# Optimization experiments

Measured on AMD Instinct MI355X. Metric: run time of the kernel, lower is better.

Reference implementation:

```python
import jax, jax.numpy as jnp
from jax import lax
import numpy as np

D_MODEL = 1024
BATCH = 2
SEQ = 8192
DEPTH = 4

GRID_W = 64
CTX_LEN = 256

DEEPNORM_ALPHA = (2 * DEPTH) ** 0.25
DEEPNORM_BETA = (8 * DEPTH) ** -0.25
LN_EPS = 1e-6

N_EVEN = (DEPTH + 1) // 2
N_ODD = DEPTH // 2

GLA_HEADS = 4
GLA_DK = 64
GLA_DV = 128
GLA_QK_W = GLA_HEADS * GLA_DK
GLA_V_W = GLA_HEADS * GLA_DV
GLA_GATE_RANK = 16
GLA_TAU = 16.0
GLA_CHUNK = 64

MLA_HEADS = 8
MLA_NOPE = 64
MLA_ROPE = 32
MLA_V = 64
MLA_Q_RANK = 256
MLA_KV_RANK = 128
MLA_V_W = MLA_HEADS * MLA_V
MLA_SCALE = (MLA_NOPE + MLA_ROPE) ** -0.5
ROPE_BASE = 10000.0
Q_BLOCK = 128

FNET_GROUPS = 4
FNET_GROUP_CH = 128
FNET_W = FNET_GROUPS * FNET_GROUP_CH

SGU_GROUPS = 4
SGU_GROUP_CH = 128
SGU_W = SGU_GROUPS * SGU_GROUP_CH
SGU_CHUNK = 128

EVEN_IN_SIZES = (GLA_QK_W, GLA_QK_W, GLA_V_W, 2 * GLA_GATE_RANK, GLA_V_W,
                 MLA_Q_RANK, MLA_KV_RANK, MLA_ROPE, MLA_V_W)
ODD_IN_SIZES = (FNET_W, FNET_W, SGU_W, SGU_W, SGU_W)
EVEN_OUT_IN = GLA_V_W + MLA_V_W
ODD_OUT_IN = FNET_W + SGU_W


def split_cols(z, sizes):
    idx = np.cumsum(sizes)[:-1].tolist()
    return jnp.split(z, idx, axis=-1)


def layer_norm(x, g=None, b=None):
    xf = x.astype(jnp.float32)
    xc = xf - jnp.mean(xf, -1, keepdims=True)
    y = xc * lax.rsqrt(jnp.mean(xc * xc, -1, keepdims=True) + LN_EPS)
    if g is not None:
        y = y * g.astype(jnp.float32) + b.astype(jnp.float32)
    return y.astype(x.dtype)


def rms_norm(x, g):
    xf = x.astype(jnp.float32)
    y = xf * lax.rsqrt(jnp.mean(xf * xf, -1, keepdims=True) + LN_EPS)
    return (y * g.astype(jnp.float32)).astype(x.dtype)


def ada_mod(cond, w, b):
    m = jnp.dot(jax.nn.silu(cond), w) + b
    return jnp.split(m, 3, axis=-1)


def modulate(x, shift, scale):
    return layer_norm(x) * (1 + scale[..., None, :]) + shift[..., None, :]


def axial_rope_angles(n):
    rows = n // GRID_W
    row = jnp.repeat(jnp.arange(rows, dtype=jnp.float32), GRID_W)
    col = (jnp.arange(n) % GRID_W).astype(jnp.float32)
    n_freq = MLA_ROPE // 4
    inv = ROPE_BASE ** (-jnp.arange(n_freq, dtype=jnp.float32) / n_freq)
    ang = jnp.concatenate([row[:, None] * inv, col[:, None] * inv], -1)
    return jnp.cos(ang), jnp.sin(ang)


def apply_rope(x, cos, sin):
    xf = x.astype(jnp.float32)
    x1, x2 = jnp.split(xf, 2, axis=-1)
    return jnp.concatenate([x1 * cos - x2 * sin, x1 * sin + x2 * cos], -1).astype(x.dtype)


def gla_q(q):
    B, n, _ = q.shape
    return q.astype(jnp.float32).reshape(B, n, GLA_HEADS, GLA_DK) * GLA_DK ** -0.5


def gla_kvg(k, v, lr, w2, b):
    B, n, _ = k.shape
    heads = lambda a, d: a.astype(jnp.float32).reshape(B, n, GLA_HEADS, d)
    lr_dirs = jnp.split(lr.astype(jnp.float32), 2, axis=-1)
    g = tuple(
        heads(jax.nn.log_sigmoid(jnp.einsum('bnr,re->bne', lr_dirs[d], w2[d].astype(jnp.float32))
                                 + b[d].astype(jnp.float32)) / GLA_TAU, GLA_DK)
        for d in range(2))
    return heads(k, GLA_DK), heads(v, GLA_DV), g


def gla_chunk_scan(q, k, v, g, s0):
    B, n, H, _ = q.shape
    nc = n // GLA_CHUNK
    chunk = lambda a: a.reshape(B, nc, GLA_CHUNK, H, a.shape[-1])
    q, k, v, g = chunk(q), chunk(k), chunk(v), chunk(g)
    b = jnp.cumsum(g, axis=2)
    b_mid = b[:, :, GLA_CHUNK // 2 - 1:GLA_CHUNK // 2]
    b_end = b[:, :, -1:]
    att = jnp.einsum('bcthk,bcshk->bchts', q * jnp.exp(b - b_mid), k * jnp.exp(b_mid - b))
    tri = jnp.tril(jnp.ones((GLA_CHUNK, GLA_CHUNK), dtype=bool))
    o = jnp.einsum('bchts,bcshv->bcthv', jnp.where(tri, att, 0.0), v)
    ds = jnp.einsum('bcshk,bcshv->bchkv', k * jnp.exp(b_end - b), v)
    decay = jnp.exp(b_end[:, :, 0])

    def step(s, inp):
        d, dsc = inp
        return d[..., None] * s + dsc, s

    s_last, s_start = lax.scan(step, s0, (jnp.moveaxis(decay, 1, 0), jnp.moveaxis(ds, 1, 0)))
    o = o + jnp.einsum('bcthk,cbhkv->bcthv', q * jnp.exp(b), s_start)
    return o.reshape(B, n, H, v.shape[-1]), s_last


def gla_final_state(k, v, g):
    bc = jnp.cumsum(g, axis=1)
    return jnp.einsum('bshk,bshv->bhkv', k * jnp.exp(bc[:, -1:] - bc), v)


def gla_bidir(q_l, k_l, v_l, g_l, k_c, v_c, g_c, q_c):
    B, _, H, _ = k_c.shape
    ident = lambda a: a
    rev = lambda a: a[:, ::-1]
    o_l, o_c = 0.0, 0.0
    for d, order in ((0, ident), (1, rev)):
        if q_c is None:
            s_c = gla_final_state(order(k_c), order(v_c), order(g_c[d]))
        else:
            s0 = jnp.zeros((B, H, GLA_DK, GLA_DV), jnp.float32)
            oc, s_c = gla_chunk_scan(order(q_c), order(k_c), order(v_c), order(g_c[d]), s0)
            o_c = o_c + order(oc)
        ol, _ = gla_chunk_scan(order(q_l), order(k_l), order(v_l), order(g_l[d]), s_c)
        o_l = o_l + order(ol)
    return o_l, (o_c if q_c is not None else None)


def mla_q(cq, q_norm_g, w_uq, rope):
    B, n, _ = cq.shape
    q = jnp.einsum('bnr,re->bne', rms_norm(cq, q_norm_g), w_uq).reshape(B, n, MLA_HEADS, MLA_NOPE + MLA_ROPE)
    q_nope, q_rope = q[..., :MLA_NOPE], q[..., MLA_NOPE:]
    if rope is not None:
        q_rope = apply_rope(q_rope, rope[0][:, None, :], rope[1][:, None, :])
    return q_nope, q_rope


def mla_kv(ckv, kr, kv_norm_g, w_ukv, rope):
    B, n, _ = ckv.shape
    kv = jnp.einsum('bnr,re->bne', rms_norm(ckv, kv_norm_g), w_ukv).reshape(B, n, MLA_HEADS, MLA_NOPE + MLA_V)
    if rope is not None:
        kr = apply_rope(kr, rope[0], rope[1])
    return kv[..., :MLA_NOPE], kr, kv[..., MLA_NOPE:]


def mla_attend(q_nope, q_rope, k_nope, k_rope, v):
    s = (jnp.einsum('bqhd,bkhd->bhqk', q_nope, k_nope, preferred_element_type=jnp.float32)
         + jnp.einsum('bqhr,bkr->bhqk', q_rope, k_rope, preferred_element_type=jnp.float32)) * MLA_SCALE
    p = jax.nn.softmax(s, axis=-1).astype(v.dtype)
    return jnp.einsum('bhqk,bkhd->bqhd', p, v)


def mla_latent_blocks(q_nope, q_rope, k_nope, k_rope, v):
    B, n = q_nope.shape[:2]
    nb = n // Q_BLOCK
    blocks = lambda a: jnp.moveaxis(a.reshape(B, nb, Q_BLOCK, *a.shape[2:]), 1, 0)
    o = lax.map(lambda qs: mla_attend(qs[0], qs[1], k_nope, k_rope, v), (blocks(q_nope), blocks(q_rope)))
    return jnp.moveaxis(o, 0, 1).reshape(B, n, MLA_V_W)


def even_mixer(h_lat, h_ctx, need_ctx_out, rope, w_in, gla_w2, gla_b, gla_norm_g,
               q_norm_g, w_uq, kv_norm_g, w_ukv, w_out):
    B, n, _ = h_lat.shape
    L = h_ctx.shape[1]
    proj = lambda h: split_cols(jnp.einsum('bnd,de->bne', h, w_in), EVEN_IN_SIZES)
    gq_l, gk_l, gv_l, glr_l, gg_l, cq_l, ckv_l, kr_l, mg_l = proj(h_lat)
    gq_c, gk_c, gv_c, glr_c, gg_c, cq_c, ckv_c, kr_c, mg_c = proj(h_ctx)

    k_l, v_l, g_l = gla_kvg(gk_l, gv_l, glr_l, gla_w2, gla_b)
    k_c, v_c, g_c = gla_kvg(gk_c, gv_c, glr_c, gla_w2, gla_b)
    o_gl, o_gc = gla_bidir(gla_q(gq_l), k_l, v_l, g_l, k_c, v_c, g_c,
                           gla_q(gq_c) if need_ctx_out else None)
    y_gla = rms_norm(o_gl, gla_norm_g).reshape(B, n, GLA_V_W).astype(h_lat.dtype) * jax.nn.silu(gg_l)

    kn_c, krot_c, vm_c = mla_kv(ckv_c, kr_c, kv_norm_g, w_ukv, None)
    kn_l, krot_l, vm_l = mla_kv(ckv_l, kr_l, kv_norm_g, w_ukv, rope)
    qn_l, qr_l = mla_q(cq_l, q_norm_g, w_uq, rope)
    o_ml = mla_latent_blocks(qn_l, qr_l,
                             jnp.concatenate([kn_c, kn_l], 1),
                             jnp.concatenate([krot_c, krot_l], 1),
                             jnp.concatenate([vm_c, vm_l], 1))
    y_mla = o_ml * jax.nn.silu(mg_l)
    y_lat = jnp.einsum('bne,ed->bnd', jnp.concatenate([y_gla, y_mla], -1), w_out)

    y_ctx = None
    if need_ctx_out:
        yg_c = rms_norm(o_gc, gla_norm_g).reshape(B, L, GLA_V_W).astype(h_ctx.dtype) * jax.nn.silu(gg_c)
        qn_c, qr_c = mla_q(cq_c, q_norm_g, w_uq, None)
        ym_c = mla_attend(qn_c, qr_c, kn_c, krot_c, vm_c).reshape(B, L, MLA_V_W) * jax.nn.silu(mg_c)
        y_ctx = jnp.einsum('bne,ed->bnd', jnp.concatenate([yg_c, ym_c], -1), w_out)
    return y_lat, y_ctx


def odd_mixer(h, w_in, sgu_w, sgu_b, w_out):
    B, n, _ = h.shape
    f, f_gate, u, v, s_gate = split_cols(jnp.einsum('bnd,de->bne', h, w_in), ODD_IN_SIZES)
    fg = f.astype(jnp.float32).reshape(B, n, FNET_GROUPS, FNET_GROUP_CH)
    fr = jnp.fft.fft2(fg, axes=(1, 3), norm='ortho').real.reshape(B, n, FNET_W).astype(h.dtype)
    y_f = fr * jax.nn.silu(f_gate)
    u = jax.nn.gelu(u, approximate=False)
    vg = layer_norm(jax.nn.gelu(v, approximate=False).reshape(B, n // SGU_CHUNK, SGU_CHUNK, SGU_GROUPS, SGU_GROUP_CH))
    sv = jnp.einsum('gts,bcsgd->bctgd', sgu_w, vg) + sgu_b.T[:, :, None]
    y_s = u * sv.reshape(B, n, SGU_W) * jax.nn.silu(s_gate)
    return jnp.einsum('bne,ed->bnd', jnp.concatenate([y_f, y_s], -1), w_out)


def setup_inputs(seed: int = 0) -> dict:
    key = jax.random.key(seed)
    ks = iter(jax.random.split(key, 24))
    nrm = lambda shape, scale: jax.random.normal(next(ks), shape, jnp.float32) * scale
    D = D_MODEL
    return {
        "x": nrm((BATCH, SEQ, D), 1.0),
        "c": nrm((BATCH, D), 1.0),
        "ctx": nrm((BATCH, CTX_LEN, D), 1.0),
        "c_ctx": nrm((D,), 1.0),
        "ada_w": nrm((DEPTH, D, 3 * D), D ** -0.5),
        "ada_b": nrm((DEPTH, 3 * D), 0.02),
        "post_ln_g": 1.0 + nrm((DEPTH, D), 0.02),
        "post_ln_b": nrm((DEPTH, D), 0.02),
        "even_w_in": nrm((N_EVEN, D, sum(EVEN_IN_SIZES)), D ** -0.5),
        "gla_w2": nrm((N_EVEN, 2, GLA_GATE_RANK, GLA_QK_W), GLA_GATE_RANK ** -0.5),
        "gla_b": nrm((N_EVEN, 2, GLA_QK_W), 0.1),
        "gla_norm_g": 1.0 + nrm((N_EVEN, GLA_DV), 0.02),
        "mla_q_norm_g": 1.0 + nrm((N_EVEN, MLA_Q_RANK), 0.02),
        "mla_w_uq": nrm((N_EVEN, MLA_Q_RANK, MLA_HEADS * (MLA_NOPE + MLA_ROPE)), MLA_Q_RANK ** -0.5),
        "mla_kv_norm_g": 1.0 + nrm((N_EVEN, MLA_KV_RANK), 0.02),
# ... rest of the reference not shown
```

## Files before the change

### kernel.hip

```cpp
#include <hip/hip_runtime.h>
#include <hip/hip_cooperative_groups.h>
#include <cstdio>
#include <cstdint>
namespace cg = cooperative_groups;

typedef unsigned short bf16;
using bf16x8 = __attribute__((ext_vector_type(8))) short;
using f32x4 = __attribute__((ext_vector_type(4))) float;
using u32x4 = __attribute__((ext_vector_type(4))) unsigned;
using u32x2 = __attribute__((ext_vector_type(2))) unsigned;
using f32x16 = __attribute__((ext_vector_type(16))) float;
using s16x4 = __attribute__((ext_vector_type(4))) short;
typedef __bf16 hwbf16x2 __attribute__((ext_vector_type(2)));
#define MFMA32(a, b, c) __builtin_amdgcn_mfma_f32_32x32x16_bf16((a), (b), (c), 0, 0, 0)
#define DI __device__ __forceinline__
#define NT 256
#ifndef PROBE
#define PROBE 0
#endif

constexpr int D = 1024, NB = 2, S = 8192, L = 256, T = S + L;
constexpr int MLAT = NB * S, MCTX = NB * L, MT = MLAT + MCTX;
constexpr int LDP = 2560;
constexpr float ALPHA = 1.6817928305074290f;
// ... 10 lines not shown
constexpr size_t WS_TAB = al(WS_WL + (size_t)13 * 1024 * 1024);
constexpr size_t WS_HY  = al(WS_TAB + (size_t)2 * 1024 * 1024);
constexpr size_t WS_P   = al(WS_HY + (size_t)MT * D * 2);
constexpr size_t WS_U   = al(WS_P + (size_t)MT * LDP * 2);
constexpr size_t WS_Q   = WS_U;
constexpr size_t WS_QC  = al(WS_Q + (size_t)NB * 8 * S * 96 * 2);
constexpr size_t WS_K   = al(WS_QC + (size_t)NB * 8 * L * 96 * 2);
constexpr size_t WS_VT  = al(WS_K + (size_t)NB * 8 * T * 96 * 2);
constexpr size_t WS_G   = al(WS_VT + (size_t)NB * 8 * 64 * T * 2);
constexpr size_t WS_DEC = al(WS_G + (size_t)4 * 132 * 4 * 8192 * 2);
static_assert(WS_DEC + (size_t)4 * 132 * 4 * 64 * 4 <= WS_G + (size_t)MT * 512 * 6, "DS/DEC");
constexpr size_t WS_OG  = al(WS_G + (size_t)MT * 512 * 2);
constexpr size_t WS_END_EVEN = al(WS_OG + (size_t)MT * 512 * 4);
constexpr size_t WS_ZN  = WS_U;
constexpr size_t WS_VG  = al(WS_ZN + (size_t)MT * 1024 * 2);
constexpr size_t WS_ZT  = WS_U;
constexpr size_t WS_ZTC = al(WS_ZT + (size_t)NB * 512 * 128 * 128 * 2);
constexpr size_t WS_UT  = al(WS_ZTC + (size_t)NB * 512 * 512 * 2);
constexpr size_t WS_VGT = al(WS_UT + (size_t)NB * 64 * 512 * 256 * 2);
constexpr size_t WS_END_ODD = al(WS_VGT + (size_t)528 * 128 * 128 * 2);
constexpr size_t WS_END = WS_END_EVEN > WS_END_ODD ? WS_END_EVEN : WS_END_ODD;
static_assert(WS_END <= (size_t)256 * 1024 * 1024, "workspace");
constexpr size_t WL_IN = 0, WL_OUT = (size_t)2560 * 1024 * 2, WL_UQ = WL_OUT + (size_t)1024 * 1024 * 2, WL_UKV = WL_UQ + (size_t)768 * 256 * 2,
                 WL_SGU = WL_UKV + (size_t)1024 * 128 * 2, WL_END = WL_SGU + (size_t)4 * 128 * 128 * 2;
constexpr size_t WL_W2F = (size_t)8448 * 1024;
static_assert(WL_END <= WL_W2F && WL_W2F + (size_t)8192 * 256 * 2 <= (size_t)13 * 1024 * 1024, "WL");
constexpr size_t TBB_CS128 = (size_t)1280 * 1024, TBB_W1 = TBB_CS128 + 256 * 128 * 2, TBB_W256 = TBB_W1 + 128 * 128 * 2, TBB_END = TBB_W256 + 256 * 512 * 2;
static_assert(TBB_END <= (size_t)2 * 1024 * 1024, "TAB");
constexpr int TB_C128 = 0, TB_S128 = 128, TB_C8K = 256, TB_S8K = 256 + 8192, TB_ROPE = 256 + 16384;

struct Params {
  const float *x, *c, *ctx, *c_ctx, *ada_w, *ada_b, *post_g, *post_b, *even_w_in, *gla_w2, *gla_b, *gla_norm_g,
      *q_norm_g, *w_uq, *kv_norm_g, *w_ukv, *even_w_out, *odd_w_in, *sgu_w, *sgu_b, *odd_w_out;
  float* out; unsigned char* ws;
};

DI int otid() { int t = threadIdx.x; asm volatile("" : "+v"(t)); return t; }
DI float bf2f(bf16 v) { return __uint_as_float(((unsigned)v) << 16); }
DI bf16 f2bf(float f) { unsigned u = __float_as_uint(f); u += 0x7fffu + ((u >> 16) & 1u); return (bf16)(u >> 16); }
DI float silu(float x) { return x * __builtin_amdgcn_rcpf(1.f + __expf(-x)); }
DI float erf_as(float x) {
  const float ax = fabsf(x);
  const float t = __builtin_amdgcn_rcpf(1.f + 0.3275911f * ax);
  const float poly = t * (0.254829592f + t * (-0.284496736f + t * (1.421413741f + t * (-1.453152027f + t * 1.061405429f))));
  const float y = 1.f - poly * __builtin_amdgcn_exp2f(-1.4426950408889634f * ax * ax);
  return copysignf(y, x);
}
DI float gelu(float x) { return 0.5f * x * (1.f + erf_as(x * 0.70710678118654752f)); }
DI float logsigmoid(float z) { return fminf(z, 0.f) - log1pf(__expf(-fabsf(z))); }
DI float logsigmoid_fast(float z) { return -0.6931471805599453f * __builtin_amdgcn_logf(1.f + __builtin_amdgcn_exp2f(-1.4426950408889634f * fmaxf(z, -80.f))); }
template <int CTRL> DI float dpp_add(float v) { return v + __builtin_bit_cast(float, __builtin_amdgcn_update_dpp(0, __builtin_bit_cast(int, v), CTRL, 0xf, 0xf, false)); }
DI float wave_sum(float v) {
  v = dpp_add<0x128>(v); v = dpp_add<0x124>(v); v = dpp_add<0x122>(v); v = dpp_add<0x121>(v);
  v += __shfl_xor(v, 16);
  const unsigned u = __float_as_uint(v);
  auto r = __builtin_amdgcn_permlane32_swap(u, u, false, false);
  return __uint_as_float(r[0]) + __uint_as_float(r[1]);
}
DI int mod_row(int row) { return row < MLAT ? (row >> 13) : 2; }

struct Ctx {
  Params p;
  float* sm;
  DI float* MOD() const { return (float*)(p.ws + WS_MOD); }
  DI float* XC() const { return (float*)(p.ws + WS_XC); }
  DI float* TAB() const { return (float*)(p.ws + WS_TAB); }
  DI bf16* WL() const { return (bf16*)(p.ws + WS_WL); }
  DI bf16* HY() const { return (bf16*)(p.ws + WS_HY); }
  DI bf16* P() const { return (bf16*)(p.ws + WS_P); }
  DI bf16* Q() const { return (bf16*)(p.ws + WS_Q); }
  DI bf16* QC() const { return (bf16*)(p.ws + WS_QC); }
  DI bf16* K() const { return (bf16*)(p.ws + WS_K); }
  DI bf16* VT() const { return (bf16*)(p.ws + WS_VT); }
  DI bf16* G() const { return (bf16*)(p.ws + WS_G); }
  DI float* DEC() const { return (float*)(p.ws + WS_DEC); }
  DI bf16* ZT() const { return (bf16*)(p.ws + WS_ZT); }
  DI bf16* ZTC() const { return (bf16*)(p.ws + WS_ZTC); }
  DI bf16* UT() const { return (bf16*)(p.ws + WS_UT); }
  DI bf16* VGT() const { return (bf16*)(p.ws + WS_VGT); }
  DI float* xrow(int row) const { return row < MLAT ? p.out + (size_t)row * D : XC() + (size_t)(row - MLAT) * D; }
  DI const float* xin(int row) const { return row < MLAT ? p.x + (size_t)row * D : p.ctx + (size_t)(row - MLAT) * D; }
};

DI void phase_prologue(const Ctx& c) {
  const Params& p = c.p;
  const int tid = otid();
  for (int i = tid; i < 3072; i += NT) { const float v = (i < 2048) ? p.c[i] : p.c_ctx[i - 2048]; c.sm[i] = silu(v); }
  __syncthreads();
  for (int item = blockIdx.x; item < 4 * 12 * 16; item += gridDim.x) {
    const int l = item / 192, rem = item % 192, cb = rem >> 4, ks = rem & 15, col = cb * 256 + tid;
    const float* w = p.ada_w + ((size_t)l * D + ks * 64) * 3072 + col;
    float a0 = 0.f, a1 = 0.f, a2 = 0.f;
#pragma unroll 8
    for (int d = 0; d < 64; ++d) { const float wv = w[(size_t)d * 3072]; a0 += c.sm[ks * 64 + d] * wv; a1 += c.sm[1024 + ks * 64 + d] * wv; a2 += c.sm[2048 + ks * 64 + d] * wv; }
    if (ks == 0) { const float bb = p.ada_b[l * 3072 + col]; a0 += bb; a1 += bb; a2 += bb; }
    atomicAdd(c.MOD() + (l * 3 + 0) * 3072 + col, a0); atomicAdd(c.MOD() + (l * 3 + 1) * 3072 + col, a1); atomicAdd(c.MOD() + (l * 3 + 2) * 3072 + col, a2);
  }
  __syncthreads();
  const int gt = blockIdx.x * NT + tid, gs = gridDim.x * NT;
  for (int i = gt; i < 8192 * 16; i += gs) {
    const int t = i >> 4, f = i & 15;
    const float pos = (f < 8) ? (float)(t >> 6) : (float)(t & 63);
    const float inv = powf(10000.f, -(float)(f & 7) / 8.f);
    const float ang = pos * inv;
    c.TAB()[TB_ROPE + i * 2] = cosf(ang); c.TAB()[TB_ROPE + i * 2 + 1] = sinf(ang);
  }
  {
    bf16* cs128 = (bf16*)((unsigned char*)c.TAB() + TBB_CS128);
    for (int i = gt; i < 256 * 128; i += gs) { const int n = i >> 7, cc = i & 127, ri = n >> 7, j = n & 127; float sv, cv; { const float fr_ = (float)((j * cc) & 127) / 128.f; sv = __builtin_amdgcn_sinf(fr_); cv = __builtin_amdgcn_cosf(fr_); } cs128[i] = f2bf(ri ? -sv : cv); }
    bf16* w1 = (bf16*)((unsigned char*)c.TAB() + TBB_W1);
    for (int i = gt; i < 128 * 128; i += gs) {
      const int n = i >> 7, k = i & 127, ro = n >> 6, k1 = n & 63, ri = k >> 6, t1 = k & 63; float sv, cv; { const float fr_ = (float)((k1 * t1) & 63) / 64.f; sv = __builtin_amdgcn_sinf(fr_); cv = __builtin_amdgcn_cosf(fr_); }
      w1[i] = f2bf(ro == ri ? cv : (ro ? -sv : sv));
    }
    bf16* w256 = (bf16*)((unsigned char*)c.TAB() + TBB_W256);
    for (int i = gt; i < 256 * 512; i += gs) { const int k = i >> 9, kk = i & 511, ri = kk >> 8, t = kk & 255; float sv, cv; { const float fr_ = (float)((k * t) & 255) / 256.f; sv = __builtin_amdgcn_sinf(fr_); cv = __builtin_amdgcn_cosf(fr_); } w256[i] = f2bf(ri ? sv : cv); }
    bf16* w2f = c.WL() + WL_W2F / 2;
    for (int i = gt; i < 8192 * 256; i += gs) { const int k = i >> 8, kk = i & 255, ri = kk >> 7, t2 = kk & 127; float sv, cv; { const float fr_ = (float)((k * t2) & 8191) / 8192.f; sv = __builtin_amdgcn_sinf(fr_); cv = __builtin_amdgcn_cosf(fr_); } w2f[i] = f2bf(ri ? sv : cv); }
  }
}

DI void ln_row(const Ctx& c, int row, int l_post, int l_next, int lane) {
  const Params& p = c.p;
    const bool lat = row < MLAT;
    const bool do_post = (l_post >= 0) && (lat || l_post <= 1);
    const bool do_h = (l_next >= 0) && (lat || l_next <= 2);
    if (!do_post && !do_h) return;
    if (l_post >= 0 && !do_post) return;
    const float* src = (l_post < 0) ? c.xin(row) : c.xrow(row);
    float v[16];
#pragma unroll
    for (int i = 0; i < 4; ++i) { const float4 t = *(const float4*)(src + i * 256 + lane * 4); v[i * 4] = t.x; v[i * 4 + 1] = t.y; v[i * 4 + 2] = t.z; v[i * 4 + 3] = t.w; }
    if (do_post) {
      float s = 0.f;
#pragma unroll
      for (int i = 0; i < 16; ++i) s += v[i];
      const float mean = wave_sum(s) * (1.f / D);
      float q = 0.f;
#pragma unroll
      for (int i = 0; i < 16; ++i) { v[i] -= mean; q += v[i] * v[i]; }
      const float rstd = rsqrtf(wave_sum(q) * (1.f / D) + LN_EPS);
      float* dst = c.xrow(row);
#pragma unroll
      for (int i = 0; i < 4; ++i) {
        const int col = i * 256 + lane * 4;
        const float4 g = *(const float4*)(p.post_g + l_post * D + col), b = *(const float4*)(p.post_b + l_post * D + col);
        v[i * 4] = v[i * 4] * rstd * g.x + b.x; v[i * 4 + 1] = v[i * 4 + 1] * rstd * g.y + b.y;
        v[i * 4 + 2] = v[i * 4 + 2] * rstd * g.z + b.z; v[i * 4 + 3] = v[i * 4 + 3] * rstd * g.w + b.w;
        *(float4*)(dst + col) = make_float4(v[i * 4], v[i * 4 + 1], v[i * 4 + 2], v[i * 4 + 3]);
      }
    }
    if (do_h) {
      float s = 0.f;
#pragma unroll
      for (int i = 0; i < 16; ++i) s += v[i];
      const float mean = wave_sum(s) * (1.f / D);
      float q = 0.f;
#pragma unroll
      for (int i = 0; i < 16; ++i) { v[i] -= mean; q += v[i] * v[i]; }
      const float rstd = rsqrtf(wave_sum(q) * (1.f / D) + LN_EPS);
      const float* md = c.MOD() + (l_next * 3 + mod_row(row)) * 3072;
      bf16* dst = c.HY() + (size_t)row * D;
#pragma unroll
      for (int i = 0; i < 4; ++i) {
        const int col = i * 256 + lane * 4;
        const float4 sh = *(const float4*)(md + col), sc = *(const float4*)(md + 1024 + col);
        const float h0 = v[i * 4] * rstd * (1.f + sc.x) + sh.x, h1 = v[i * 4 + 1] * rstd * (1.f + sc.y) + sh.y;
        const float h2 = v[i * 4 + 2] * rstd * (1.f + sc.z) + sh.z, h3 = v[i * 4 + 3] * rstd * (1.f + sc.w) + sh.w;
        uint2 pk; pk.x = (unsigned)f2bf(h0) | ((unsigned)f2bf(h1) << 16); pk.y = (unsigned)f2bf(h2) | ((unsigned)f2bf(h3) << 16);
        *(uint2*)(dst + col) = pk;
      }
    }
}
DI void phase_ln(const Ctx& c, int l_post, int l_next) {
  const int tid = otid(), lane = tid & 63;
  const int wv = (blockIdx.x * NT + tid) >> 6, nw = (gridDim.x * NT) >> 6;
  for (int row = wv; row < MT; row += 2 * nw) { ln_row(c, row, l_post, l_next, lane); if (row + nw < MT) ln_row(c, row + nw, l_post, l_next, lane); }
}

constexpr int GEMM_LDS_BF16 = 2 * 2 * 128 * 72;
template <int TRANS, class AP, class BP, class Epi>
DI void mfma_gemm_tile(const AP& aptr, const BP& bptr, int m0, int n0, int K, const Epi& epi, bf16* lds) {
  const int tid = otid(), lane = tid & 63, wave = __builtin_amdgcn_readfirstlane(tid >> 6);
  const int wm = (wave >> 1) * 64, wn = (wave & 1) * 64;
  const int lr = tid >> 3, lc = ((tid & 7) ^ (lr & 7)) * 8;
  const int l16 = lane & 15, lq = lane >> 4;
  const bf16* ap[4]; const bf16* bp[4];
#pragma unroll
  for (int i = 0; i < 4; ++i) { ap[i] = aptr(m0 + lr + 32 * i) + lc; bp[i] = bptr(n0 + lr + 32 * i) + lc; }
  f32x4 acc[4][4];
#pragma unroll
  for (int i = 0; i < 4; ++i)
#pragma unroll
    for (int j = 0; j < 4; ++j) acc[i][j] = f32x4{0.f, 0.f, 0.f, 0.f};
  const int nk = K >> 6;
#define GEMM_STAGE(buf, ks) do { bf16* As_ = lds + (buf) * (2 * 128 * 64); bf16* Bs_ = As_ + 128 * 64; \
    _Pragma("unroll") for (int i = 0; i < 4; ++i) { \
      __builtin_amdgcn_global_load_lds((const unsigned*)(ap[i] + (ks) * 64), (__attribute__((address_space(3))) unsigned*)(As_ + (i * 256 + wave * 64) * 8), 16, 0, 0); \
      __builtin_amdgcn_global_load_lds((const unsigned*)(bp[i] + (ks) * 64), (__attribute__((address_space(3))) unsigned*)(Bs_ + (i * 256 + wave * 64) * 8), 16, 0, 0); } } while (0)
  GEMM_STAGE(0, 0);
  if (nk > 1) GEMM_STAGE(1, 1);
// ... 344 lines not shown
        const int mt = sp >> 1, s2 = sp & 1;
        float e[8];
#pragma unroll
        for (int j = 0; j < 8; ++j) { e[j] = __builtin_amdgcn_exp2f(st[mt][8 * s2 + j]); ps += e[j]; }
        u32x4 pk;
        pk[0] = pk2(e[0], e[1]); pk[1] = pk2(e[2], e[3]); pk[2] = pk2(e[4], e[5]); pk[3] = pk2(e[6], e[7]);
        const bf16x8 pf = __builtin_bit_cast(bf16x8, pk);
#pragma unroll
        for (int vt = 0; vt < 2; ++vt) {
          const bf16* vp = Vs + (32 * vt + r) * AV_LD + 32 * mt + 16 * s2 + 4 * hh;
          const s16x4 lo = *(const s16x4*)(vp), hi = *(const s16x4*)(vp + 8);
          const bf16x8 a = __builtin_shufflevector(lo, hi, 0, 1, 2, 3, 4, 5, 6, 7);
          ot[qs][vt] = MFMA32(a, pf, ot[qs][vt]);
        }
      }
      lsum[qs] += ps;
    }
  }
  __syncthreads();
#pragma unroll
  for (int qs = 0; qs < 2; ++qs) {
    const float inv = 1.f / xhalf_sum(lsum[qs]);
    const int row = rowbase + wave * 64 + qs * 32 + r;
    const bf16* mg = c.P() + (size_t)row * LDP + C_MG + h * 64;
    bf16* dst = c.HY() + (size_t)row * D + 512 + h * 64;
#pragma unroll
    for (int vt = 0; vt < 2; ++vt)
#pragma unroll
      for (int g = 0; g < 4; ++g) {
        const int vd = 32 * vt + 8 * g + 4 * hh;
        const f32x4 g4 = unpk4(*(const u32x2*)(mg + vd));
        f32x4 o = {ot[qs][vt][4 * g] * inv * silu(g4[0]), ot[qs][vt][4 * g + 1] * inv * silu(g4[1]), ot[qs][vt][4 * g + 2] * inv * silu(g4[2]), ot[qs][vt][4 * g + 3] * inv * silu(g4[3])};
        *(u32x2*)(dst + vd) = pk4(o);
      }
  }
}

DI void row_rstd(const bf16* base, int ncols, float* rs) {
  const int tid = otid(), row = tid >> 1, half = tid & 1;
  const bf16* pp = base + (size_t)row * LDP + half * (ncols >> 1);
  float ss = 0.f;
  for (int i = 0; i < (ncols >> 4); ++i) {
    const u32x4 u = *(const u32x4*)(pp + i * 8);
#pragma unroll
    for (int j = 0; j < 4; ++j) { const float a = __uint_as_float(u[j] << 16), b = __uint_as_float(u[j] & 0xffff0000u); ss += a * a + b * b; }
  }
  ss += __shfl_xor(ss, 1);
  if (!half) rs[row] = rsqrtf(ss / (float)ncols + LN_EPS);
  __syncthreads();
}
struct RowPos { int b, pos; bool lat; };
DI RowPos row_pos(int m) { RowPos r; r.lat = m < MLAT; if (r.lat) { r.b = m >> 13; r.pos = m & 8191; } else { const int mc = m - MLAT; r.b = mc >> 8; r.pos = mc & 255; } return r; }

struct EpiQ { bf16* Q; bf16* QC; const float* rope; const float* rs; int m0;
  DI void operator()(int m, int n, f32x4 v) const {
    const float sc = rs[m - m0] * QSCALE;
    const int h = n / 96, j = n - h * 96;
    const RowPos rp = row_pos(m);
    bf16* dst = rp.lat ? Q + ((size_t)(rp.b * 8 + h) * S + rp.pos) * 96 + j : QC + ((size_t)(rp.b * 8 + h) * L + rp.pos) * 96 + j;
    f32x4 o;
    if (j < 64 || !rp.lat) { o = v * sc; }
    else {
      const float4 cs = *(const float4*)(rope + (rp.pos * 16 + ((j - 64) >> 1)) * 2);
      o[0] = (v[0] * cs.x - v[1] * cs.y) * sc; o[1] = (v[0] * cs.y + v[1] * cs.x) * sc;
      o[2] = (v[2] * cs.z - v[3] * cs.w) * sc; o[3] = (v[2] * cs.w + v[3] * cs.z) * sc;
    }
    *(u32x2*)dst = pk4(o);
  } };
struct EpiK { bf16* K; const float* rs; int m0;
  DI void operator()(int m, int n, f32x4 v) const {
    const RowPos rp = row_pos(m); const int pos = rp.lat ? L + rp.pos : rp.pos, h = n >> 6, j = n & 63;
    *(u32x2*)(K + ((size_t)(rp.b * 8 + h) * T + pos) * 96 + j) = pk4(v * rs[m - m0]);
  } };
struct EpiV { bf16* VT; const float* rs; int m0;
  DI void operator()(int m, int n, f32x4 v) const {
    const RowPos rp = row_pos(m); const int pos = rp.lat ? L + rp.pos : rp.pos, h = n >> 6, vd = n & 63;
    const float4 r4 = *(const float4*)(rs + (m - m0));
    f32x4 o = {v[0] * r4.x, v[1] * r4.y, v[2] * r4.z, v[3] * r4.w};
    *(u32x2*)(VT + ((size_t)(rp.b * 8 + h) * 64 + vd) * T + pos) = pk4(o);
  } };

constexpr int GL = 72;
DI int gla_row0(int b, int cm) { return cm < 128 ? b * S + cm * 64 : MLAT + b * L + (cm - 128) * 64; }
DI void gla_gates(const Ctx& c, int li, const float* LR, int h, int dir, float (&bv)[16], float& bmid, float& bend, float* sred) {
  const Params& p = c.p;
  const int tid = otid(), k = tid & 63, tq = tid >> 6;
  float w2r[16];
#pragma unroll
  for (int r = 0; r < 16; ++r) w2r[r] = p.gla_w2[((size_t)(li * 2 + dir) * 16 + r) * 256 + h * 64 + k];
  const float bias = p.gla_b[(li * 2 + dir) * 256 + h * 64 + k];
#pragma unroll
  for (int i = 0; i < 16; ++i) {
    const float* lr = LR + (16 * tq + i) * 32 + dir * 16;
    float z = bias;
#pragma unroll
    for (int j = 0; j < 4; ++j) {
      const f32x4 f = *(const f32x4*)(lr + 4 * j);
      z += f[0] * w2r[4 * j] + f[1] * w2r[4 * j + 1] + f[2] * w2r[4 * j + 2] + f[3] * w2r[4 * j + 3];
    }
    bv[i] = logsigmoid_fast(z) * (1.f / 16.f);
  }
  if (dir == 0) {
#pragma unroll
    for (int i = 1; i < 16; ++i) bv[i] += bv[i - 1];
    sred[tq * 64 + k] = bv[15];
  } else {
#pragma unroll
    for (int i = 14; i >= 0; --i) bv[i] += bv[i + 1];
    sred[tq * 64 + k] = bv[0];
  }
  __syncthreads();
  const float s0 = sred[k], s1 = sred[64 + k], s2 = sred[128 + k], s3 = sred[192 + k];
  bend = s0 + s1 + s2 + s3;
  float off;
  if (dir == 0) { off = (tq > 0 ? s0 : 0.f) + (tq > 1 ? s1 : 0.f) + (tq > 2 ? s2 : 0.f); bmid = s0 + s1; }
  else { off = (tq < 3 ? s3 : 0.f) + (tq < 2 ? s2 : 0.f) + (tq < 1 ? s1 : 0.f); bmid = s2 + s3; }
#pragma unroll
  for (int i = 0; i < 16; ++i) bv[i] += off;
  __syncthreads();
}
constexpr int GVR = 136;
DI void gla_stage64(const bf16* src, bf16* dst) {
  const int tid = otid();
#pragma unroll
  for (int i = 0; i < 2; ++i) { const int ci = tid + 256 * i, t = ci >> 3, cc = (ci & 7) * 8; *(u32x4*)(dst + t * GL + cc) = *(const u32x4*)(src + (size_t)t * LDP + cc); }
}
DI void gla_stage_v_lr(const Ctx& c, int row0, int h, bf16* Vraw, float* LR) {
  const int tid = otid();
  const bf16* src = c.P() + (size_t)row0 * LDP + C_GV + h * 128;
#pragma unroll
  for (int i = 0; i < 4; ++i) { const int ci = tid + 256 * i, t = ci >> 4, cc = (ci & 15) * 8; *(u32x4*)(Vraw + t * GVR + cc) = *(const u32x4*)(src + (size_t)t * LDP + cc); }
  { const int t = tid >> 2, cc = (tid & 3) * 8; const u32x4 u = *(const u32x4*)(c.P() + (size_t)(row0 + t) * LDP + C_GLR + cc);
    float* d = LR + t * 32 + cc;
    *(f32x4*)d = f32x4{__uint_as_float(u[0] << 16), __uint_as_float(u[0] & 0xffff0000u), __uint_as_float(u[1] << 16), __uint_as_float(u[1] & 0xffff0000u)};
    *(f32x4*)(d + 4) = f32x4{__uint_as_float(u[2] << 16), __uint_as_float(u[2] & 0xffff0000u), __uint_as_float(u[3] << 16), __uint_as_float(u[3] & 0xffff0000u)}; }
}
DI void gla_transpose_v(const bf16* Vraw, bf16* VTs) {
  const int tid = otid(), v = tid & 127, half = tid >> 7;
#pragma unroll
  for (int i = 0; i < 4; ++i) {
    u32x4 w;
#pragma unroll
    for (int j = 0; j < 4; ++j) w[j] = (unsigned)Vraw[(32 * half + 8 * i + 2 * j) * GVR + v] | ((unsigned)Vraw[(32 * half + 8 * i + 2 * j + 1) * GVR + v] << 16);
    *(u32x4*)(VTs + v * GL + 32 * half + 8 * i) = w;
  }
}
DI bf16x8 ldfrag(const bf16* tile, int row, int kk, int lq) { return *(const bf16x8*)(tile + row * GL + kk * 32 + lq * 8); }
#define MFMA16(a, b, c) __builtin_amdgcn_mfma_f32_16x16x32_bf16((a), (b), (c), 0, 0, 0)

DI void gla_g1_item(const Ctx& c, int l, int item, bf16* lds) {
  const int li = l >> 1;
  const int tid = otid(), lane = tid & 63, wave = tid >> 6, l16 = lane & 15, lq = lane >> 4, k = tid & 63, tq = tid >> 6;
  const int cm = item % 132, bh = item / 132, h = bh & 3, b = bh >> 2;
  const int row0 = gla_row0(b, cm);
  bf16* VTs = lds; bf16* KBT = lds + 9216; float* sred = (float*)(lds + 13824); float* LR = (float*)(lds + 14336); bf16* Kraw = lds + 18432; bf16* Vraw = lds + 23040;
  gla_stage64(c.P() + (size_t)row0 * LDP + C_GK + h * 64, Kraw);
  gla_stage_v_lr(c, row0, h, Vraw, LR);
  __syncthreads();
  float kreg[16];
#pragma unroll
  for (int i = 0; i < 16; ++i) kreg[i] = bf2f(Kraw[(16 * tq + i) * GL + k]);
  gla_transpose_v(Vraw, VTs);
  for (int dir = 0; dir < 2; ++dir) {
    float bv[16], bmid, bend;
    gla_gates(c, li, LR, h, dir, bv, bmid, bend, sred);
    u32x4 w0, w1;
    {
      float kv[16];
#pragma unroll
      for (int i = 0; i < 16; ++i) kv[i] = kreg[i] * __expf(bend - bv[i]);
#pragma unroll
      for (int j = 0; j < 4; ++j) { w0[j] = pk2(kv[2 * j], kv[2 * j + 1]); w1[j] = pk2(kv[8 + 2 * j], kv[8 + 2 * j + 1]); }
    }
    *(u32x4*)(KBT + k * GL + 16 * tq) = w0; *(u32x4*)(KBT + k * GL + 16 * tq + 8) = w1;
    const size_t sidx = ((size_t)((b * 2 + dir) * 132 + cm) * 4 + h);
    if (tq == 0) c.DEC()[sidx * 64 + k] = __expf(bend);
    __syncthreads();
    f32x4 acc[2][4];
#pragma unroll
    for (int i = 0; i < 2; ++i)
#pragma unroll
      for (int j = 0; j < 4; ++j) acc[i][j] = f32x4{0.f, 0.f, 0.f, 0.f};
#pragma unroll
    for (int kk = 0; kk < 2; ++kk) {
      bf16x8 af[2], bfr[4];
#pragma unroll
      for (int i = 0; i < 2; ++i) af[i] = ldfrag(VTs, 32 * wave + 16 * i + l16, kk, lq);
#pragma unroll
      for (int j = 0; j < 4; ++j) bfr[j] = ldfrag(KBT, 16 * j + l16, kk, lq);
#pragma unroll
      for (int i = 0; i < 2; ++i)
#pragma unroll
        for (int j = 0; j < 4; ++j) acc[i][j] = MFMA16(bfr[j], af[i], acc[i][j]);
    }
    bf16* dsp = c.G() + sidx * 8192;
#pragma unroll
    for (int i = 0; i < 2; ++i)
#pragma unroll
      for (int j = 0; j < 4; ++j) *(u32x2*)(dsp + (32 * wave + 16 * i + l16) * 64 + 16 * j + 4 * lq) = pk4(acc[i][j]);
    __syncthreads();
  }
}

DI void gla_g2(const Ctx& c) {
  const int gt = blockIdx.x * NT + otid(), gs = gridDim.x * NT;
  for (int i = gt; i < 16 * 8192; i += gs) {
    const int e = i & 8191, kk = e & 63, q = i >> 13, h = q & 3, bd = q >> 2, dir = bd & 1;
    float st = 0.f;
    for (int c0 = 0; c0 < 132; c0 += 12) {
      float dsv[12], dec[12]; bf16* pd[12];
#pragma unroll
      for (int j = 0; j < 12; ++j) {
        const int ci = c0 + j;
        const int cm = dir ? (131 - ci) : (ci < 4 ? 128 + ci : ci - 4);
        const size_t sidx = (size_t)(bd * 132 + cm) * 4 + h;
        pd[j] = c.G() + sidx * 8192 + e;
        dsv[j] = bf2f(*pd[j]); dec[j] = c.DEC()[sidx * 64 + kk];
      }
#pragma unroll
      for (int j = 0; j < 12; ++j) { *pd[j] = f2bf(st); st = dec[j] * st + dsv[j]; }
    }
  }
}

DI void gla_g3_item(const Ctx& c, int l, int item, bf16* lds) {
  const Params& p = c.p; const int li = l >> 1;
  const int tid = otid(), lane = tid & 63, wave = tid >> 6, l16 = lane & 15, lq = lane >> 4, k = tid & 63, tq = tid >> 6;
  const int ncm = (l == 0) ? 132 : 128;
  const int cm = item % ncm, bh = item / ncm, h = bh & 3, b = bh >> 2;
  const int row0 = gla_row0(b, cm);
  bf16* X1 = lds; bf16* X2 = lds + 64 * GL; bf16* VTs = lds + 128 * GL; bf16* STs = lds + 256 * GL; float* sred = (float*)(lds + 384 * GL);
  float* LR = (float*)(lds + 384 * GL + 512);
  gla_stage64(c.P() + (size_t)row0 * LDP + C_GQ + h * 64, X1);
  gla_stage64(c.P() + (size_t)row0 * LDP + C_GK + h * 64, X2);
  gla_stage_v_lr(c, row0, h, STs, LR);
  __syncthreads();
  float qreg[16], kreg[16];
#pragma unroll
  for (int i = 0; i < 16; ++i) { qreg[i] = bf2f(X1[(16 * tq + i) * GL + k]) * 0.125f; kreg[i] = bf2f(X2[(16 * tq + i) * GL + k]); }
  gla_transpose_v(STs, VTs);
  __syncthreads();
  f32x4 o[8];
#pragma unroll
  for (int j = 0; j < 8; ++j) o[j] = f32x4{0.f, 0.f, 0.f, 0.f};
  for (int dir = 0; dir < 2; ++dir) {
    u32x4 stg[4];
    {
      const bf16* sp = c.G() + ((size_t)((b * 2 + dir) * 132 + cm) * 4 + h) * 8192;
#pragma unroll
      for (int i = 0; i < 4; ++i) { const int ci = tid + 256 * i; stg[i] = *(const u32x4*)(sp + (ci >> 3) * 64 + (ci & 7) * 8); }
    }
    float bv[16], bmid, bend;
    gla_gates(c, li, LR, h, dir, bv, bmid, bend, sred);
    float qb[16];
#pragma unroll
    for (int i = 0; i < 16; ++i) {
      X1[(16 * tq + i) * GL + k] = f2bf(qreg[i] * __expf(bv[i] - bmid));
      X2[(16 * tq + i) * GL + k] = f2bf(kreg[i] * __expf(bmid - bv[i]));
      qb[i] = qreg[i] * __expf(bv[i]);
    }
    __syncthreads();
    f32x4 att[4];
#pragma unroll
    for (int j = 0; j < 4; ++j) att[j] = f32x4{0.f, 0.f, 0.f, 0.f};
#pragma unroll
    for (int kk = 0; kk < 2; ++kk) {
      const bf16x8 af = ldfrag(X1, 16 * wave + l16, kk, lq);
#pragma unroll
      for (int j = 0; j < 4; ++j) att[j] = MFMA16(ldfrag(X2, 16 * j + l16, kk, lq), af, att[j]);
    }
    __syncthreads();
    {
      const int t = 16 * wave + l16;
#pragma unroll
      for (int j = 0; j < 4; ++j) {
        f32x4 a = att[j];
#pragma unroll
        for (int r = 0; r < 4; ++r) { const int s_ = 16 * j + 4 * lq + r; if (dir == 0 ? (s_ > t) : (s_ < t)) a[r] = 0.f; }
        *(u32x2*)(X1 + t * GL + 16 * j + 4 * lq) = pk4(a);
      }
#pragma unroll
      for (int i = 0; i < 16; ++i) X2[(16 * tq + i) * GL + k] = f2bf(qb[i]);
#pragma unroll
      for (int i = 0; i < 4; ++i) { const int ci = tid + 256 * i; *(u32x4*)(STs + (ci >> 3) * GL + (ci & 7) * 8) = stg[i]; }
    }
    __syncthreads();
#pragma unroll
    for (int kk = 0; kk < 2; ++kk) {
      const bf16x8 a1 = ldfrag(X1, 16 * wave + l16, kk, lq), a2 = ldfrag(X2, 16 * wave + l16, kk, lq);
#pragma unroll
      for (int j = 0; j < 8; ++j) {
        o[j] = MFMA16(ldfrag(VTs, 16 * j + l16, kk, lq), a1, o[j]);
        o[j] = MFMA16(ldfrag(STs, 16 * j + l16, kk, lq), a2, o[j]);
      }
    }
    __syncthreads();
  }
  float ss = 0.f;
#pragma unroll
  for (int j = 0; j < 8; ++j)
#pragma unroll
    for (int r = 0; r < 4; ++r) ss += o[j][r] * o[j][r];
  ss += __shfl_xor(ss, 16); ss += __shfl_xor(ss, 32);
  const float rstd = rsqrtf(ss * (1.f / 128.f) + LN_EPS);
  const int row = row0 + 16 * wave + l16;
  const bf16* gg = c.P() + (size_t)row * LDP + C_GG + h * 128;
  bf16* dst = c.HY() + (size_t)row * D + h * 128;
#pragma unroll
  for (int j = 0; j < 8; ++j) {
    const int v = 16 * j + 4 * lq;
    const float4 gn = *(const float4*)(p.gla_norm_g + li * 128 + v);
    const f32x4 g4 = unpk4(*(const u32x2*)(gg + v));
    f32x4 y = {o[j][0] * rstd * gn.x * silu(g4[0]), o[j][1] * rstd * gn.y * silu(g4[1]), o[j][2] * rstd * gn.z * silu(g4[2]), o[j][3] * rstd * gn.w * silu(g4[3])};
    *(u32x2*)(dst + v) = pk4(y);
  }
// ... 144 lines not shown
  *(u32x2*)(HY + (size_t)row * D + m) = pk4(o); } };

DI void phase_odd_c(const Ctx& c, bf16* lds) {
  for (int it = blockIdx.x; it < 512; it += gridDim.x) {
    const int bk = it >> 2, b = bk >> 6, k1 = bk & 63, mt = it & 3;
    mfma_gemm_tile<1>(RowPtr{c.UT() + (size_t)bk * 512 * 256, 256}, BPStage2{c.WL() + WL_W2F / 2, k1}, mt * 128, 0, 256, EpiStage2{c.P(), c.HY(), b, k1}, lds);
  }
}


#define LAS __attribute__((address_space(3)))
#define XB_TMO      128
#define XB_XCNT(j)  (256  + 64 * (j))
#define XB_XSUB(j)  (1280 + 64 * (j))
#define XB_XGEN(j)  (2304 + 64 * (j))
#define XB_TOP      3328
#define XB_TOPGEN   3392
#define XCD_BAR_WORDS 3456
#define XB_SPIN_CAP (1u << 22)
DI unsigned xb_ld(unsigned* p) { return __hip_atomic_load(p, __ATOMIC_RELAXED, __HIP_MEMORY_SCOPE_AGENT); }
DI unsigned xb_add(unsigned* p, unsigned v) { return __hip_atomic_fetch_add(p, v, __ATOMIC_RELAXED, __HIP_MEMORY_SCOPE_AGENT); }
DI unsigned xb_xcc_id() { return (unsigned)__builtin_amdgcn_s_getreg((3 << 11) | 20) & 0xFu; }
#define XB_SPIN(cond, bar) do { unsigned _sp = 0; while (cond) { __builtin_amdgcn_s_sleep(1); \
    if ((++_sp & 255u) == 0u) { if (xb_ld(&(bar)[XB_TMO])) break; if (_sp > XB_SPIN_CAP) { atomicAdd(&(bar)[XB_TMO], 1u); break; } } } } while (0)
struct XcdBarrier { unsigned* bar; unsigned x; volatile unsigned* st; };
DI XcdBarrier xcd_barrier_post(unsigned* bar, volatile unsigned* st) {
  XcdBarrier b; b.bar = bar; b.x = xb_xcc_id(); b.st = st;
  if (threadIdx.x == 0) (void)xb_add(&bar[XB_XCNT(b.x)], 1u);
  return b;
}
DI void xcd_barrier_complete(unsigned* bar, unsigned x, unsigned& nloc, unsigned& nx) {
  const unsigned G = gridDim.x * gridDim.y * gridDim.z;
  unsigned sum, cnt, mine, sp = 0u;
  for (;;) {
    sum = 0u; cnt = 0u; mine = 0u;
#pragma unroll
    for (unsigned j = 0; j < 16; ++j) { const unsigned cc = xb_ld(&bar[XB_XCNT(j)]); sum += cc; cnt += (cc > 0u) ? 1u : 0u; mine = (j == x) ? cc : mine; }
    if (sum == G) break;
    __builtin_amdgcn_s_sleep(1);
    if ((++sp & 255u) == 0u) { if (xb_ld(&bar[XB_TMO])) break; if (sp > XB_SPIN_CAP) { atomicAdd(&bar[XB_TMO], 1u); break; } }
  }
  nloc = mine > 0u ? mine : 1u; nx = cnt > 0u ? cnt : 1u;
}
DI void xcd_barrier(const XcdBarrier& b) {
  asm volatile("s_waitcnt vmcnt(0)" ::: "memory");
  __syncthreads();
  if (threadIdx.x == 0) {
    unsigned* bar = b.bar;
    __builtin_amdgcn_s_waitcnt(0);
    unsigned nloc = b.st[0], nx = b.st[1];
    if (nloc == 0u) { xcd_barrier_complete(bar, b.x, nloc, nx); b.st[0] = nloc; b.st[1] = nx; }
    const unsigned old = xb_add(&bar[XB_XSUB(b.x)], 1u);
    const unsigned gen = old / nloc;
    if (old + 1u == (gen + 1u) * nloc) {
      __builtin_amdgcn_fence(__ATOMIC_RELEASE, "agent");
      asm volatile("s_waitcnt vmcnt(0)" ::: "memory");
      const unsigned og = xb_add(&bar[XB_TOP], 1u);
      const unsigned tg = og / nx;
      if (og + 1u == (tg + 1u) * nx) xb_add(&bar[XB_TOPGEN], 1u);
      else XB_SPIN(xb_ld(&bar[XB_TOPGEN]) == tg, bar);
      __builtin_amdgcn_fence(__ATOMIC_ACQUIRE, "agent");
      xb_add(&bar[XB_XGEN(b.x)], 1u);
      asm volatile("s_waitcnt vmcnt(0)" ::: "memory");
    } else {
      XB_SPIN(xb_ld(&bar[XB_XGEN(b.x)]) == gen, bar);
      __builtin_amdgcn_fence(__ATOMIC_ACQUIRE, "agent");
      asm volatile("s_waitcnt vmcnt(0)" ::: "memory");
    }
  }
  __syncthreads();
}

__global__ void __launch_bounds__(NT, 2) fwd_kernel(Params p) {
  cg::grid_group grid = cg::this_grid();
  __shared__ __attribute__((aligned(16))) bf16 lds[GEMM_LDS_BF16 + 256];
  float* sm = (float*)lds;
  unsigned char* ws = p.ws;
  Ctx c{p, sm};
  __shared__ unsigned bar_st[2];
  if (threadIdx.x == 0) { bar_st[0] = 0u; bar_st[1] = 0u; }
  __syncthreads();
  (void)xcd_barrier_post((unsigned*)(ws + WS_BAR), bar_st);
#define SYNC() do { XcdBarrier b_; b_.bar = (unsigned*)(p.ws + WS_BAR); b_.x = xb_xcc_id(); b_.st = bar_st; xcd_barrier(b_); } while (0)
  phase_prologue(c);
  phase_wconv_in(c, 0);
  SYNC();
  if (p.out == nullptr) grid.sync();
  phase_ln(c, -1, 0);
  SYNC();
  for (int l = 0; l < 4; ++l) {
    const int li = l >> 1;
    const int rows_in = (l <= 2) ? MT : MLAT, rows_out = (l <= 1) ? MT : MLAT;
    phase_wconv_rest(c, l);
    if ((l & 1) == 0) {
      mfma_gemm_big(RowPtr{c.HY(), D}, RowPtr{c.WL() + WL_IN / 2, D}, rows_in, 2560, D, EpiStoreP4{c.P()}, lds);
      SYNC();
      if (PROBE & 1) { mfma_gemm_big(RowPtr{c.HY(), D}, RowPtr{c.WL() + WL_IN / 2, D}, rows_in, 2560, D, EpiStoreP4{c.P()}, lds); SYNC(); }
      phase_even_b(c, l, lds);
      SYNC();
      if (PROBE & 4) { phase_even_b(c, l, lds); SYNC(); }
      phase_even_c(c, l, lds);
      SYNC();
      phase_even_d(c, l, lds);
      SYNC();
      if (PROBE & 4) { phase_even_d(c, l, lds); SYNC(); }
    } else {
      mfma_gemm_big(RowPtr{c.HY(), D}, RowPtr{c.WL() + WL_IN / 2, D}, rows_in, 2560, D, EpiStoreP4{c.P()}, lds);
      SYNC();
      if (PROBE & 1) { mfma_gemm_big(RowPtr{c.HY(), D}, RowPtr{c.WL() + WL_IN / 2, D}, rows_in, 2560, D, EpiStoreP4{c.P()}, lds); SYNC(); }
      phase_odd_a(c, l, lds);
      SYNC();
      if (PROBE & 8) { phase_odd_a(c, l, lds); SYNC(); }
      phase_odd_b(c, l, lds);
      SYNC();
      if (PROBE & 8) { phase_odd_b(c, l, lds); SYNC(); }
      phase_odd_c(c, lds);
      SYNC();
      if (PROBE & 8) { phase_odd_c(c, lds); SYNC(); }
    }
    if (l < 3) phase_wconv_in(c, l + 1);
    mfma_gemm_big(RowPtr{c.HY(), D}, RowPtr{c.WL() + WL_OUT / 2, D}, MLAT, D, D, EpiResid4{p.x, p.ctx, p.out, c.XC(), c.MOD(), l}, lds);
    if (rows_out > MLAT)
      for (int t = blockIdx.x; t < 32; t += gridDim.x)
        mfma_gemm_tile<0>(RowPtr{c.HY(), D}, RowPtr{c.WL() + WL_OUT / 2, D}, MLAT + (t >> 3) * 128, (t & 7) * 128, D, EpiResid4{p.x, p.ctx, p.out, c.XC(), c.MOD(), l}, lds);
    SYNC();
    phase_ln(c, l, l < 3 ? l + 1 : -1);
    if (l < 3) SYNC();
  }
}

extern "C" void kernel_launch(void* const* d_in, const int* in_sizes, int n_in, void* d_out, int out_size, void* d_ws, size_t ws_size,
                              hipStream_t stream) {
  static int grid_blocks = 0;
  if (!grid_blocks) {
    int dev = 0, cus = 0, per_cu = 0;
    hipGetDevice(&dev);
    hipDeviceGetAttribute(&cus, hipDeviceAttributeMultiprocessorCount, dev);
    hipOccupancyMaxActiveBlocksPerMultiprocessor(&per_cu, fwd_kernel, NT, 0);
    if (per_cu < 1) per_cu = 1;
    if (per_cu > 2) per_cu = 2;
    grid_blocks = cus * per_cu;
    if (ws_size < WS_END) fprintf(stderr, "kernel_launch: workspace too small: %zu < %zu\n", ws_size, (size_t)WS_END);
  }
  (void)hipMemsetAsync((unsigned char*)d_ws + WS_BAR, 0, WS_XC - WS_BAR, stream);
  Params p{};
  const float** pp = (const float**)&p;
  for (int i = 0; i < 21; ++i) pp[i] = (const float*)d_in[i];
  p.out = (float*)d_out; p.ws = (unsigned char*)d_ws;
  void* args[] = {&p};
  hipError_t e = hipLaunchCooperativeKernel((void*)fwd_kernel, dim3(grid_blocks), dim3(NT), args, 0, stream);
  if (e != hipSuccess) fprintf(stderr, "cooperative launch failed: %s (grid %d)\n", hipGetErrorString(e), grid_blocks);
}
```

Before: 2.497 ms.

## Split prologue so layer-0 LN overlaps remaining modulation and table setup

The prologue's adaLN modulation GEMV is split: only layer 0's items run before the first barrier, and the remaining layers' modulation, the trig tables and the input weight conversion now run after the initial LayerNorm phase, removing one serialized phase boundary. Trig table generation switches from the raw hardware sin/cos builtins to sincospif, and new C128/S128/C8K tables are filled. The GLA low-rank gate staging keeps bf16 in LDS instead of expanding to fp32, halving that buffer and its shared-memory traffic. The risk is that the extra prologue work now sits after LN in the same phase, and sincospif is costlier than the builtin for the large W2F table.

```diff
diff --git a/kernel.hip b/kernel.hip
--- a/kernel.hip
+++ b/kernel.hip
@@ -116,12 +116,12 @@
   DI const float* xin(int row) const { return row < MLAT ? p.x + (size_t)row * D : p.ctx + (size_t)(row - MLAT) * D; }
 };
 
-DI void phase_prologue(const Ctx& c) {
+DI void phase_prologue(const Ctx& c, int item_lo, int item_hi, bool tables) {
   const Params& p = c.p;
   const int tid = otid();
   for (int i = tid; i < 3072; i += NT) { const float v = (i < 2048) ? p.c[i] : p.c_ctx[i - 2048]; c.sm[i] = silu(v); }
   __syncthreads();
-  for (int item = blockIdx.x; item < 4 * 12 * 16; item += gridDim.x) {
+  for (int item = item_lo + blockIdx.x; item < item_hi; item += gridDim.x) {
     const int l = item / 192, rem = item % 192, cb = rem >> 4, ks = rem & 15, col = cb * 256 + tid;
     const float* w = p.ada_w + ((size_t)l * D + ks * 64) * 3072 + col;
     float a0 = 0.f, a1 = 0.f, a2 = 0.f;
@@ -131,7 +131,10 @@
     atomicAdd(c.MOD() + (l * 3 + 0) * 3072 + col, a0); atomicAdd(c.MOD() + (l * 3 + 1) * 3072 + col, a1); atomicAdd(c.MOD() + (l * 3 + 2) * 3072 + col, a2);
   }
   __syncthreads();
+  if (!tables) return;
   const int gt = blockIdx.x * NT + tid, gs = gridDim.x * NT;
+  for (int i = gt; i < 128; i += gs) { float sv, cv; sincospif(2.f * (float)i / 128.f, &sv, &cv); c.TAB()[TB_C128 + i] = cv; c.TAB()[TB_S128 + i] = sv; }
+  for (int i = gt; i < 8192; i += gs) { float sv, cv; sincospif(2.f * (float)i / 8192.f, &sv, &cv); c.TAB()[TB_C8K + i] = cv; c.TAB()[TB_S8K + i] = sv; }
   for (int i = gt; i < 8192 * 16; i += gs) {
     const int t = i >> 4, f = i & 15;
     const float pos = (f < 8) ? (float)(t >> 6) : (float)(t & 63);
@@ -141,16 +144,16 @@
   }
   {
     bf16* cs128 = (bf16*)((unsigned char*)c.TAB() + TBB_CS128);
-    for (int i = gt; i < 256 * 128; i += gs) { const int n = i >> 7, cc = i & 127, ri = n >> 7, j = n & 127; float sv, cv; { const float fr_ = (float)((j * cc) & 127) / 128.f; sv = __builtin_amdgcn_sinf(fr_); cv = __builtin_amdgcn_cosf(fr_); } cs128[i] = f2bf(ri ? -sv : cv); }
+    for (int i = gt; i < 256 * 128; i += gs) { const int n = i >> 7, cc = i & 127, ri = n >> 7, j = n & 127; float sv, cv; sincospif(2.f * (float)((j * cc) & 127) / 128.f, &sv, &cv); cs128[i] = f2bf(ri ? -sv : cv); }
     bf16* w1 = (bf16*)((unsigned char*)c.TAB() + TBB_W1);
     for (int i = gt; i < 128 * 128; i += gs) {
-      const int n = i >> 7, k = i & 127, ro = n >> 6, k1 = n & 63, ri = k >> 6, t1 = k & 63; float sv, cv; { const float fr_ = (float)((k1 * t1) & 63) / 64.f; sv = __builtin_amdgcn_sinf(fr_); cv = __builtin_amdgcn_cosf(fr_); }
+      const int n = i >> 7, k = i & 127, ro = n >> 6, k1 = n & 63, ri = k >> 6, t1 = k & 63; float sv, cv; sincospif(2.f * (float)((k1 * t1) & 63) / 64.f, &sv, &cv);
       w1[i] = f2bf(ro == ri ? cv : (ro ? -sv : sv));
     }
     bf16* w256 = (bf16*)((unsigned char*)c.TAB() + TBB_W256);
-    for (int i = gt; i < 256 * 512; i += gs) { const int k = i >> 9, kk = i & 511, ri = kk >> 8, t = kk & 255; float sv, cv; { const float fr_ = (float)((k * t) & 255) / 256.f; sv = __builtin_amdgcn_sinf(fr_); cv = __builtin_amdgcn_cosf(fr_); } w256[i] = f2bf(ri ? sv : cv); }
+    for (int i = gt; i < 256 * 512; i += gs) { const int k = i >> 9, kk = i & 511, ri = kk >> 8, t = kk & 255; float sv, cv; sincospif(2.f * (float)((k * t) & 255) / 256.f, &sv, &cv); w256[i] = f2bf(ri ? sv : cv); }
     bf16* w2f = c.WL() + WL_W2F / 2;
-    for (int i = gt; i < 8192 * 256; i += gs) { const int k = i >> 8, kk = i & 255, ri = kk >> 7, t2 = kk & 127; float sv, cv; { const float fr_ = (float)((k * t2) & 8191) / 8192.f; sv = __builtin_amdgcn_sinf(fr_); cv = __builtin_amdgcn_cosf(fr_); } w2f[i] = f2bf(ri ? sv : cv); }
+    for (int i = gt; i < 8192 * 256; i += gs) { const int k = i >> 8, kk = i & 255, ri = kk >> 7, t2 = kk & 127; float sv, cv; sincospif(2.f * (float)((k * t2) & 8191) / 8192.f, &sv, &cv); w2f[i] = f2bf(ri ? sv : cv); }
   }
 }
 
@@ -661,7 +664,7 @@
 
 constexpr int GL = 72;
 DI int gla_row0(int b, int cm) { return cm < 128 ? b * S + cm * 64 : MLAT + b * L + (cm - 128) * 64; }
-DI void gla_gates(const Ctx& c, int li, const float* LR, int h, int dir, float (&bv)[16], float& bmid, float& bend, float* sred) {
+DI void gla_gates(const Ctx& c, int li, const bf16* LR, int h, int dir, float (&bv)[16], float& bmid, float& bend, float* sred) {
   const Params& p = c.p;
   const int tid = otid(), k = tid & 63, tq = tid >> 6;
   float w2r[16];
@@ -670,12 +673,13 @@
   const float bias = p.gla_b[(li * 2 + dir) * 256 + h * 64 + k];
 #pragma unroll
   for (int i = 0; i < 16; ++i) {
-    const float* lr = LR + (16 * tq + i) * 32 + dir * 16;
+    const bf16* lr = LR + (16 * tq + i) * 32 + dir * 16;
+    const u32x4 u0 = *(const u32x4*)lr, u1 = *(const u32x4*)(lr + 8);
     float z = bias;
 #pragma unroll
     for (int j = 0; j < 4; ++j) {
-      const f32x4 f = *(const f32x4*)(lr + 4 * j);
-      z += f[0] * w2r[4 * j] + f[1] * w2r[4 * j + 1] + f[2] * w2r[4 * j + 2] + f[3] * w2r[4 * j + 3];
+      z += __uint_as_float(u0[j] << 16) * w2r[2 * j] + __uint_as_float(u0[j] & 0xffff0000u) * w2r[2 * j + 1];
+      z += __uint_as_float(u1[j] << 16) * w2r[8 + 2 * j] + __uint_as_float(u1[j] & 0xffff0000u) * w2r[8 + 2 * j + 1];
     }
     bv[i] = logsigmoid_fast(z) * (1.f / 16.f);
   }
@@ -704,15 +708,12 @@
 #pragma unroll
   for (int i = 0; i < 2; ++i) { const int ci = tid + 256 * i, t = ci >> 3, cc = (ci & 7) * 8; *(u32x4*)(dst + t * GL + cc) = *(const u32x4*)(src + (size_t)t * LDP + cc); }
 }
-DI void gla_stage_v_lr(const Ctx& c, int row0, int h, bf16* Vraw, float* LR) {
+DI void gla_stage_v_lr(const Ctx& c, int row0, int h, bf16* Vraw, bf16* LR) {
   const int tid = otid();
   const bf16* src = c.P() + (size_t)row0 * LDP + C_GV + h * 128;
 #pragma unroll
   for (int i = 0; i < 4; ++i) { const int ci = tid + 256 * i, t = ci >> 4, cc = (ci & 15) * 8; *(u32x4*)(Vraw + t * GVR + cc) = *(const u32x4*)(src + (size_t)t * LDP + cc); }
-  { const int t = tid >> 2, cc = (tid & 3) * 8; const u32x4 u = *(const u32x4*)(c.P() + (size_t)(row0 + t) * LDP + C_GLR + cc);
-    float* d = LR + t * 32 + cc;
-    *(f32x4*)d = f32x4{__uint_as_float(u[0] << 16), __uint_as_float(u[0] & 0xffff0000u), __uint_as_float(u[1] << 16), __uint_as_float(u[1] & 0xffff0000u)};
-    *(f32x4*)(d + 4) = f32x4{__uint_as_float(u[2] << 16), __uint_as_float(u[2] & 0xffff0000u), __uint_as_float(u[3] << 16), __uint_as_float(u[3] & 0xffff0000u)}; }
+  { const int t = tid >> 2, cc = (tid & 3) * 8; *(u32x4*)(LR + t * 32 + cc) = *(const u32x4*)(c.P() + (size_t)(row0 + t) * LDP + C_GLR + cc); }
 }
 DI void gla_transpose_v(const bf16* Vraw, bf16* VTs) {
   const int tid = otid(), v = tid & 127, half = tid >> 7;
@@ -732,7 +733,7 @@
   const int tid = otid(), lane = tid & 63, wave = tid >> 6, l16 = lane & 15, lq = lane >> 4, k = tid & 63, tq = tid >> 6;
   const int cm = item % 132, bh = item / 132, h = bh & 3, b = bh >> 2;
   const int row0 = gla_row0(b, cm);
-  bf16* VTs = lds; bf16* KBT = lds + 9216; float* sred = (float*)(lds + 13824); float* LR = (float*)(lds + 14336); bf16* Kraw = lds + 18432; bf16* Vraw = lds + 23040;
+  bf16* VTs = lds; bf16* KBT = lds + 9216; float* sred = (float*)(lds + 13824); bf16* LR = lds + 14336; bf16* Kraw = lds + 16384; bf16* Vraw = lds + 20992;
   gla_stage64(c.P() + (size_t)row0 * LDP + C_GK + h * 64, Kraw);
   gla_stage_v_lr(c, row0, h, Vraw, LR);
   __syncthreads();
@@ -809,7 +810,7 @@
   const int cm = item % ncm, bh = item / ncm, h = bh & 3, b = bh >> 2;
   const int row0 = gla_row0(b, cm);
   bf16* X1 = lds; bf16* X2 = lds + 64 * GL; bf16* VTs = lds + 128 * GL; bf16* STs = lds + 256 * GL; float* sred = (float*)(lds + 384 * GL);
-  float* LR = (float*)(lds + 384 * GL + 512);
+  bf16* LR = lds + 384 * GL + 512;
   gla_stage64(c.P() + (size_t)row0 * LDP + C_GQ + h * 64, X1);
   gla_stage64(c.P() + (size_t)row0 * LDP + C_GK + h * 64, X2);
   gla_stage_v_lr(c, row0, h, STs, LR);
@@ -1120,11 +1121,12 @@
   __syncthreads();
   (void)xcd_barrier_post((unsigned*)(ws + WS_BAR), bar_st);
 #define SYNC() do { XcdBarrier b_; b_.bar = (unsigned*)(p.ws + WS_BAR); b_.x = xb_xcc_id(); b_.st = bar_st; xcd_barrier(b_); } while (0)
-  phase_prologue(c);
-  phase_wconv_in(c, 0);
+  phase_prologue(c, 0, 192, false);
   SYNC();
   if (p.out == nullptr) grid.sync();
   phase_ln(c, -1, 0);
+  phase_prologue(c, 192, 768, true);
+  phase_wconv_in(c, 0);
   SYNC();
   for (int l = 0; l < 4; ++l) {
     const int li = l >> 1;
```

Result: no change. 2.488 ms (-0.4%).
